# Performance work log

Measured on AMD Instinct MI355X. Metric: run time of the kernel, lower is better.

## Reference

```python
"""Hybrid diffusion / flow-matching backbone over latent tokens with an un-noised context prefix.

DEPTH interleaved layers: even layers use a bidirectional HGRN2 gated linear recurrence
(state expansion, chunkwise form), odd layers use a short gated convolution mixer
(y = W_out(B * conv3(C * xin))). Every layer is followed by a squared-ReLU MLP. Pre-RMSNorm
with adaLN shift/scale/gate from SiLU(c) for latent tokens and SiLU(c_ctx) for context tokens.
Context tokens pass through the same weights and read only context; latent recurrent scans
start from the final context state of their direction.

Inputs: x (B, SEQ, D), c (B, D), ctx (B, CTX_LEN, D), c_ctx (D,), per-layer weights.
Output: latent stream (B, SEQ, D) after a final RMSNorm.
"""
import jax, jax.numpy as jnp
from jax import lax

D_MODEL = 1024
BATCH = 4
SEQ = 8192
DEPTH = 4

GRID_W = 64
CTX_LEN = 256
N_MIXERS = 2
HGRN_HEAD_DIM = 128
HGRN_HEADS = D_MODEL // HGRN_HEAD_DIM
CHUNK = 64
CONV_WIDTH = 3
D_FF = 4 * D_MODEL
N_REC_LAYERS = (DEPTH + N_MIXERS - 1) // N_MIXERS
N_CONV_LAYERS = DEPTH // N_MIXERS
EPS = 1e-6


def _rmsnorm(x, gain):
    x32 = x.astype(jnp.float32)
    y = x32 * lax.rsqrt(jnp.mean(x32 * x32, axis=-1, keepdims=True) + EPS)
    return (y * gain.astype(jnp.float32)).astype(x.dtype)


def _modulate(h, shift, scale):
    return h * (1 + scale) + shift


def _mlp(h, w1, w2):
    return jnp.square(jax.nn.relu(h @ w1)) @ w2


def _heads(t):
    return t.reshape(*t.shape[:-1], HGRN_HEADS, HGRN_HEAD_DIM).astype(jnp.float32)


def _to_chunks(t):
    b, l, h, e = t.shape
    return t.reshape(b, l // CHUNK, CHUNK, h, e).transpose(1, 0, 3, 2, 4)


def _gla_chunkwise(q, k, v, g, s0):
    '''S_t = diag(exp(g_t)) S_{t-1} + k_t^T v_t ; o_t = q_t S_t.
    q, k, g: (B, L, H, K); v: (B, L, H, V); s0: (B, H, K, V). Returns o (B, L, H, V), S_L.'''
    bsz, l, h, _ = q.shape
    lower = jnp.tril(jnp.ones((CHUNK, CHUNK), dtype=bool))

    def step(s, blk):
        qb, kb, vb, gb = blk
        cum = jnp.cumsum(gb, axis=2)
        ref = cum[:, :, CHUNK // 2 - 1:CHUNK // 2]
        last = cum[:, :, -1:]
        o_inter = jnp.einsum('bhck,bhkv->bhcv', qb * jnp.exp(cum), s)
        scores = jnp.einsum('bhck,bhsk->bhcs', qb * jnp.exp(cum - ref), kb * jnp.exp(ref - cum))
        scores = jnp.where(lower, scores, 0.0)
        o_intra = jnp.einsum('bhcs,bhsv->bhcv', scores, vb)
        s_new = jnp.exp(last[:, :, 0, :, None]) * s + jnp.einsum(
            'bhsk,bhsv->bhkv', kb * jnp.exp(last - cum), vb)
        return s_new, o_inter + o_intra

    s_fin, o = lax.scan(step, s0, (_to_chunks(q), _to_chunks(k), _to_chunks(v), _to_chunks(g)))
    o = o.transpose(1, 0, 3, 2, 4).reshape(bsz, l, h, v.shape[-1])
    return o, s_fin


def _gla_final_state(k, v, g):
    cum = jnp.cumsum(g, axis=1)
    return jnp.einsum('blhk,blhv->bhkv', k * jnp.exp(cum[:, -1:] - cum), v)


def _flip(t, direction):
    return jnp.flip(t, axis=1) if direction == 1 else t


def _hgrn2_inputs(h, w_in, lb, with_query):
    n_parts = 5 if with_query else 3
    parts = jnp.split(h @ w_in[:, :n_parts * D_MODEL], n_parts, axis=-1)
    v = _heads(parts[2])
    dirs = []
    for d in range(2):
        lb_d = lb[d].reshape(HGRN_HEADS, HGRN_HEAD_DIM)
        f = lb_d + (1.0 - lb_d) * jax.nn.sigmoid(_heads(parts[d]))
        dirs.append((1.0 - f, jnp.log(f)))
    if with_query:
        return v, dirs, jax.nn.silu(_heads(parts[3])), parts[4]
    return v, dirs, None, None


def _hgrn2_readout(o, gate, gnorm, w_out, dtype):
    o = o * lax.rsqrt(jnp.mean(o * o, axis=-1, keepdims=True) + EPS)
    o = o * gnorm.astype(jnp.float32).reshape(HGRN_HEADS, HGRN_HEAD_DIM) * jax.nn.silu(_heads(gate))
    return o.reshape(*o.shape[:-2], D_MODEL).astype(dtype) @ w_out


def _hgrn2_mixer(h, hc, w_in, lb, gnorm, w_out, ctx_out):
    '''Bidirectional HGRN2. h: latent (B, L, D); hc: context (B, CTX_LEN, D).
    Each direction: context scan from zero, latent scan from that direction's final context state.'''
    v, dirs, q, gate = _hgrn2_inputs(h, w_in, lb, True)
    vc, dirs_c, qc, gate_c = _hgrn2_inputs(hc, w_in, lb, ctx_out)
    bsz = h.shape[0]
    o_dirs, oc_dirs = [], []
    for d in range(2):
        k, g = dirs[d]
        kc, gc = dirs_c[d]
        if ctx_out:
            s0 = jnp.zeros((bsz, HGRN_HEADS, HGRN_HEAD_DIM, HGRN_HEAD_DIM), jnp.float32)
            oc_d, s_ctx = _gla_chunkwise(_flip(qc, d), _flip(kc, d), _flip(vc, d), _flip(gc, d), s0)
            oc_dirs.append(_flip(oc_d, d))
        else:
            s_ctx = _gla_final_state(_flip(kc, d), _flip(vc, d), _flip(gc, d))
        o_d, _ = _gla_chunkwise(_flip(q, d), _flip(k, d), _flip(v, d), _flip(g, d), s_ctx)
        o_dirs.append(_flip(o_d, d))
    y = _hgrn2_readout(o_dirs[0] + o_dirs[1], gate, gnorm, w_out, h.dtype)
    yc = _hgrn2_readout(oc_dirs[0] + oc_dirs[1], gate_c, gnorm, w_out, hc.dtype) if ctx_out else None
    return y, yc


def _dwconv(z, w, b, axis):
    n = z.shape[axis]
    half = CONV_WIDTH // 2
    pad = [(0, 0)] * z.ndim
    pad[axis] = (half, half)
    zp = jnp.pad(z, pad)
    y = b
    for tap in range(CONV_WIDTH):
        y = y + w[tap] * lax.slice_in_dim(zp, tap, tap + n, axis=axis)
    return y


def _shortconv_mixer(h, w_in, w, b, w_out, axis):
    gate_b, gate_c, xin = jnp.split(h @ w_in, 3, axis=-1)
    return (gate_b * _dwconv(gate_c * xin, w, b, axis)) @ w_out


def setup_inputs(seed: int = 0) -> dict:
    key = jax.random.key(seed)
    ks = jax.random.split(key, 19)
    nrm = jax.random.normal
    f32 = jnp.float32
    d = D_MODEL
    return {
        'x': nrm(ks[0], (BATCH, SEQ, d), f32),
        'c': nrm(ks[1], (BATCH, d), f32),
        'ctx': nrm(ks[2], (BATCH, CTX_LEN, d), f32),
        'c_ctx': nrm(ks[3], (d,), f32),
        'ada_w': nrm(ks[4], (DEPTH, d, 6 * d), f32) * (0.5 * d ** -0.5),
        'ada_b': 0.02 * nrm(ks[5], (DEPTH, 6 * d), f32),
        'norm1': 1.0 + 0.02 * nrm(ks[6], (DEPTH, d), f32),
        'norm2': 1.0 + 0.02 * nrm(ks[7], (DEPTH, d), f32),
        'norm_f': 1.0 + 0.02 * nrm(ks[8], (d,), f32),
        'mlp_w1': nrm(ks[9], (DEPTH, d, D_FF), f32) * d ** -0.5,
        'mlp_w2': nrm(ks[10], (DEPTH, D_FF, d), f32) * D_FF ** -0.5,
        'hgrn_w_in': nrm(ks[11], (N_REC_LAYERS, d, 5 * d), f32) * d ** -0.5,
        'hgrn_lb': nrm(ks[12], (2, N_REC_LAYERS, d), f32),
        'hgrn_gnorm': 1.0 + 0.02 * nrm(ks[13], (N_REC_LAYERS, d), f32),
        'hgrn_w_out': nrm(ks[14], (N_REC_LAYERS, d, d), f32) * d ** -0.5,
        'conv_w_in': nrm(ks[15], (N_CONV_LAYERS, d, 3 * d), f32) * d ** -0.5,
        'conv_w': nrm(ks[16], (N_CONV_LAYERS, CONV_WIDTH, d), f32) * CONV_WIDTH ** -0.5,
        'conv_b': 0.02 * nrm(ks[17], (N_CONV_LAYERS, d), f32),
        'conv_w_out': nrm(ks[18], (N_CONV_LAYERS, d, d), f32) * d ** -0.5,
    }


def reference(x, c, ctx, c_ctx, ada_w, ada_b, norm1, norm2, norm_f, mlp_w1, mlp_w2,
              hgrn_w_in, hgrn_lb, hgrn_gnorm, hgrn_w_out, conv_w_in, conv_w, conv_b, conv_w_out):
    bsz, seq, _ = x.shape
    rows = seq // GRID_W
    lb_p = jax.nn.softmax(hgrn_lb.astype(jnp.float32), axis=1)
    lower_bounds = jnp.cumsum(lb_p, axis=1) - lb_p[:, :1]
    silu_c = jax.nn.silu(c)
    silu_cc = jax.nn.silu(c_ctx)
    last_rec = ((DEPTH - 1) // N_MIXERS) * N_MIXERS
    x_ctx = ctx
    for i in range(DEPTH):
        j = i // N_MIXERS
        recurrent = i % N_MIXERS == 0
        ctx_live = i < last_rec
        sh1, sc1, g1, sh2, sc2, g2 = jnp.split((silu_c @ ada_w[i] + ada_b[i])[:, None, :], 6, axis=-1)
        h = _modulate(_rmsnorm(x, norm1[i]), sh1, sc1)
        if ctx_live or recurrent:
            csh1, csc1, cg1, csh2, csc2, cg2 = jnp.split(silu_cc @ ada_w[i] + ada_b[i], 6)
            hc = _modulate(_rmsnorm(x_ctx, norm1[i]), csh1, csc1)
        if recurrent:
            y, yc = _hgrn2_mixer(h, hc, hgrn_w_in[j], lower_bounds[:, j], hgrn_gnorm[j],
                                 hgrn_w_out[j], ctx_live)
        else:
            axis = 2 if j % 2 == 0 else 1
            y = _shortconv_mixer(h.reshape(bsz, rows, GRID_W, D_MODEL), conv_w_in[j], conv_w[j],
                                 conv_b[j], conv_w_out[j], axis).reshape(bsz, seq, D_MODEL)
            yc = _shortconv_mixer(hc, conv_w_in[j], conv_w[j], conv_b[j], conv_w_out[j], 1) if ctx_live else None
        x = x + g1 * y
        x = x + g2 * _mlp(_modulate(_rmsnorm(x, norm2[i]), sh2, sc2), mlp_w1[i], mlp_w2[i])
        if ctx_live:
            x_ctx = x_ctx + cg1 * yc
            x_ctx = x_ctx + cg2 * _mlp(_modulate(_rmsnorm(x_ctx, norm2[i]), csh2, csc2), mlp_w1[i], mlp_w2[i])
    return _rmsnorm(x, norm_f)
```

## Files before the change

kernel.hip:

```cpp
#include <hip/hip_runtime.h>
#include <hip/hip_cooperative_groups.h>
#include <cstdio>
namespace cg = cooperative_groups;

#define LAS __attribute__((address_space(3)))
typedef unsigned short bf16_t;
typedef short bf16x8 __attribute__((ext_vector_type(8)));
typedef float f32x4 __attribute__((ext_vector_type(4)));
typedef unsigned u32x4 __attribute__((ext_vector_type(4)));
typedef unsigned u32x2 __attribute__((ext_vector_type(2)));
typedef float f32x2 __attribute__((ext_vector_type(2)));

constexpr int DM = 1024, NB = 4, SEQ = 8192, CTXL = 256, DFF = 4096;
constexpr int ML = NB * SEQ;
constexpr int MC = NB * CTXL;
constexpr int MT = ML + MC;
constexpr float EPS = 1e-6f;

constexpr size_t WS_X = 0;
constexpr size_t WS_Z = WS_X + (size_t)MT * DM * 4;
constexpr size_t WS_WIN = WS_Z + (size_t)MT * 5120 * 2;
constexpr size_t WS_WOUT = WS_WIN + (size_t)5120 * 1024 * 2;
constexpr size_t WS_W1 = WS_WOUT + (size_t)1024 * 1024 * 2;
constexpr size_t WS_W2 = WS_W1 + (size_t)4096 * 1024 * 2;
constexpr size_t WS_DB = WS_W2 + (size_t)4096 * 1024 * 2;
constexpr size_t WS_MOD = WS_DB + (size_t)2048 * 128 * 4;
constexpr size_t WS_LB = WS_MOD + (size_t)4 * 5 * 6144 * 4;
constexpr size_t WS_BAR = WS_LB + (size_t)2 * 2 * 1024 * 4;
constexpr size_t WS_END = WS_BAR + (size_t)3456 * 4;

constexpr int LDS_MAIN = 131072;
constexpr int LDS_BYTES = LDS_MAIN + 16;

struct Params { const float* in[19]; float* out; unsigned char* ws; };

__device__ __forceinline__ float bf2f(bf16_t b) { return __uint_as_float(((unsigned)b) << 16); }
__device__ __forceinline__ bf16_t f2bf(float f) { unsigned u = __float_as_uint(f); u += 0x7FFFu + ((u >> 16) & 1u); return (bf16_t)(u >> 16); }
typedef __bf16 bf16v2_t __attribute__((ext_vector_type(2)));
__device__ __forceinline__ unsigned pk2(float lo, float hi) { const f32x2 v = {lo, hi}; const bf16v2_t r = __builtin_convertvector(v, bf16v2_t); return __builtin_bit_cast(unsigned, r); }
__device__ __forceinline__ float sigmoidf_(float z) { return __builtin_amdgcn_rcpf(1.0f + __expf(-z)); }
__device__ __forceinline__ float siluf_(float z) { return z * __builtin_amdgcn_rcpf(1.0f + __expf(-z)); }

namespace pg8 {
constexpr int BM = 256, BK = 64, HALF = 128, HTB = HALF * BK * 2, NXCD = 8, WGM = 8;
__device__ __forceinline__ int lds_byte(int r, int c) { const int st = (r >> 4) * 2 + (c >> 5), rr = r & 15, cc = c & 31, ob = rr * 64 + cc * 2; return st * 1024 + (ob ^ (((ob >> 9) & 1) << 5)); }
__device__ __forceinline__ void stage_rc(int b, int& R, int& C) { const int st = b / 1024, sb = b % 1024, swz = sb ^ (((sb >> 9) & 1) << 5); R = (st >> 1) * 16 + swz / 64; C = (st & 1) * 32 + (swz % 64) / 2; }
__device__ __forceinline__ int perm32(int rho) { const int n = rho >> 4, i = rho & 15; return 8 * (i >> 2) + 4 * n + (i & 3); }

struct Unit { int pm, pn; };
struct Gemm { const bf16_t* A; const bf16_t* Bt; int M, N, K, lda; };

struct StaticOrder {
    int nM, nN, nwg, G, c;
    __device__ void init(int M, int N, int G_, int c_) { nM = M / BM; nN = N / BM; nwg = nM * nN; G = G_; c = c_; }
    __device__ bool next(int i, Unit& u) const {
        const long L = (long)i * G + c; if (L >= nwg) return false;
        int wgid = (int)L; { const int q = nwg / NXCD, r = nwg % NXCD, xcd = wgid % NXCD, off = wgid / NXCD; wgid = (xcd < r ? xcd * (q + 1) : r * (q + 1) + (xcd - r) * q) + off; }
        const int nig = WGM * nN, gid = wgid / nig, fm = gid * WGM, gsz = (nM - fm) < WGM ? (nM - fm) : WGM;
        u.pm = fm + ((wgid % nig) % gsz); u.pn = (wgid % nig) / gsz; return true;
    }
};

template <class Epi>
__device__ __forceinline__ void gemm_phase(LAS unsigned char* lds, const Gemm g, const StaticOrder& S, const Epi& E) {
    int tid_ = threadIdx.x; asm volatile("" : "+v"(tid_));
    const int tid = tid_, wid = __builtin_amdgcn_readfirstlane(tid >> 6), lane = tid & 63, wr = wid >> 2, wc = wid & 3, fr = lane & 15, fq = lane >> 4;
    const int K = g.K, nt = K / BK, lda = g.lda;
    unsigned voffA[2], voffB[2];
#pragma unroll
    for (int i = 0; i < 2; ++i) { int R, C; stage_rc(tid * 16 + i * 8192, R, C); const int Rb = Epi::PERM ? ((R & ~31) + perm32(R & 31)) : R;
        voffA[i] = (unsigned)(R * lda + C) * 2u; voffB[i] = (unsigned)(Rb * K + C) * 2u; }
    const size_t kstep = (size_t)(BK * 2);
    const size_t hstepA = (size_t)HALF * lda * 2, hstepB = (size_t)HALF * K * 2;
    const size_t tstepA = 2 * hstepA, tstepB = 2 * hstepB;
    const unsigned ldsw = (unsigned)wid * 1024u;
    const int aoff = lds_byte(wr * 64 + fr, fq * 8), boff = lds_byte(wc * 32 + fr, fq * 8);
#define PG8_SA(b, h) (((b) * 2 + (h)) * HTB)
#define PG8_SB(b, h) ((4 + (b) * 2 + (h)) * HTB)
#define PG8_STAGE(bufoff, gbase, voff) do { _Pragma("unroll") for (int _i = 0; _i < 2; ++_i) \
        __builtin_amdgcn_global_load_lds((const unsigned*)((const char*)(gbase) + (voff)[_i]), (LAS unsigned*)(lds + (bufoff) + ldsw + _i * 8192), 16, 0, 0); } while (0)
#define PG8_LDA(dst, b, h) do { _Pragma("unroll") for (int m = 0; m < 4; ++m) _Pragma("unroll") for (int k = 0; k < 2; ++k) dst[m][k] = *(const LAS bf16x8*)(lds + PG8_SA(b, h) + aoff + m * 2048 + k * 1024); } while (0)
#define PG8_LDB(dst, b, h) do { _Pragma("unroll") for (int n = 0; n < 2; ++n) _Pragma("unroll") for (int k = 0; k < 2; ++k) dst[n][k] = *(const LAS bf16x8*)(lds + PG8_SB(b, h) + boff + n * 2048 + k * 1024); } while (0)
#define PG8_MMA(ai, bj, At, Bt) do { __builtin_amdgcn_s_setprio(1); _Pragma("unroll") for (int m = 0; m < 4; ++m) _Pragma("unroll") for (int n = 0; n < 2; ++n) _Pragma("unroll") for (int k = 0; k < 2; ++k) \
        acc[ai][bj][m][n] = __builtin_amdgcn_mfma_f32_16x16x32_bf16(Bt[n][k], At[m][k], acc[ai][bj][m][n], 0, 0, 0); __builtin_amdgcn_s_setprio(0); } while (0)
#define PG8_WAIT_V(n) asm volatile("s_waitcnt vmcnt(" #n ")" ::: "memory")
#define PG8_WAIT_L(n) asm volatile("s_waitcnt lgkmcnt(" #n ")" ::: "memory")
#define PG8_BAR __builtin_amdgcn_s_barrier()
#define PG8_SCHED __builtin_amdgcn_sched_barrier(0)
    Unit cur, nxt; int ui = 0;
    if (!S.next(0, cur)) return;
    f32x4 acc[2][2][4][2];
#pragma unroll
    for (int a = 0; a < 2; ++a)
#pragma unroll
        for (int b = 0; b < 2; ++b)
#pragma unroll
            for (int m = 0; m < 4; ++m)
#pragma unroll
                for (int n = 0; n < 2; ++n) acc[a][b][m][n] = (f32x4){0.f, 0.f, 0.f, 0.f};
    bf16x8 At[4][2], B0[2][2], B1[2][2];
    const char* cA = (const char*)g.A + (size_t)cur.pm * tstepA; const char* cB = (const char*)g.Bt + (size_t)cur.pn * tstepB;
    PG8_STAGE(PG8_SB(0, 0), cB, voffB); PG8_STAGE(PG8_SA(0, 0), cA, voffA); PG8_STAGE(PG8_SB(0, 1), cB + hstepB, voffB); PG8_STAGE(PG8_SA(0, 1), cA + hstepA, voffA);
    if (wr == 1) PG8_BAR;
    PG8_WAIT_V(4); PG8_BAR;
    PG8_STAGE(PG8_SB(1, 0), cB + kstep, voffB); PG8_STAGE(PG8_SA(1, 0), cA + kstep, voffA); PG8_STAGE(PG8_SB(1, 1), cB + hstepB + kstep, voffB);
    PG8_WAIT_V(6); PG8_BAR;
    for (;;) {
        const bool has_next = S.next(ui + 1, nxt);
        const char* nA = has_next ? (const char*)g.A + (size_t)nxt.pm * tstepA : cA; const char* nB = has_next ? (const char*)g.Bt + (size_t)nxt.pn * tstepB : cB;
        for (int t = 0; t < nt; t += 2) {
            const bool last = (t == nt - 2);
            const char* a1 = cA + (size_t)(t + 1) * kstep;
            const char* a2 = last ? nA : cA + (size_t)(t + 2) * kstep; const char* b2 = last ? nB : cB + (size_t)(t + 2) * kstep;
            const char* a3 = a2 + kstep; const char* b3 = b2 + kstep;
            PG8_LDB(B0, 0, 0); PG8_SCHED; PG8_LDA(At, 0, 0); PG8_STAGE(PG8_SA(1, 1), a1 + hstepA, voffA);
            PG8_WAIT_L(8); PG8_BAR; PG8_WAIT_L(0); PG8_MMA(0, 0, At, B0); PG8_BAR; PG8_SCHED;
            PG8_LDB(B1, 0, 1); PG8_STAGE(PG8_SB(0, 0), b2, voffB);
            PG8_BAR; PG8_WAIT_L(0); PG8_MMA(0, 1, At, B1); PG8_BAR;
            PG8_LDA(At, 0, 1); PG8_STAGE(PG8_SA(0, 0), a2, voffA);
            PG8_BAR; PG8_WAIT_L(0); PG8_MMA(1, 0, At, B0); PG8_BAR; PG8_SCHED;
            PG8_STAGE(PG8_SB(0, 1), b2 + hstepB, voffB);
            PG8_WAIT_V(6); PG8_BAR; PG8_MMA(1, 1, At, B1); PG8_BAR;
            PG8_LDB(B0, 1, 0); PG8_SCHED; PG8_LDA(At, 1, 0); PG8_STAGE(PG8_SA(0, 1), a2 + hstepA, voffA);
            PG8_WAIT_L(8); PG8_BAR; PG8_WAIT_L(0); PG8_MMA(0, 0, At, B0); PG8_BAR; PG8_SCHED;
            PG8_LDB(B1, 1, 1); PG8_STAGE(PG8_SB(1, 0), b3, voffB);
            PG8_BAR; PG8_WAIT_L(0); PG8_MMA(0, 1, At, B1); PG8_BAR;
            PG8_LDA(At, 1, 1); PG8_STAGE(PG8_SA(1, 0), a3, voffA);
            PG8_BAR; PG8_WAIT_L(0); PG8_MMA(1, 0, At, B0); PG8_BAR; PG8_SCHED;
            PG8_STAGE(PG8_SB(1, 1), b3 + hstepB, voffB);
            PG8_WAIT_V(6); PG8_BAR; PG8_MMA(1, 1, At, B1); PG8_BAR;
        }
        E(acc, cur, wr, wc, fr, fq);
        if (!has_next) break;
#pragma unroll
        for (int a = 0; a < 2; ++a)
#pragma unroll
            for (int b = 0; b < 2; ++b)
#pragma unroll
                for (int m = 0; m < 4; ++m)
#pragma unroll
                    for (int n = 0; n < 2; ++n) acc[a][b][m][n] = (f32x4){0.f, 0.f, 0.f, 0.f};
        cur = nxt; cA = nA; cB = nB; ++ui;
    }
    PG8_WAIT_V(0);
    if (wr == 0) PG8_BAR;
    PG8_BAR;
#undef PG8_SA
#undef PG8_SB
#undef PG8_STAGE
#undef PG8_LDA
#undef PG8_LDB
#undef PG8_MMA
#undef PG8_WAIT_V
#undef PG8_WAIT_L
#undef PG8_BAR
#undef PG8_SCHED
}
}

struct EpiHgrnIn {
    static constexpr bool PERM = true;
    bf16_t* Z; const float* lbv;
    __device__ __forceinline__ void operator()(const f32x4 (&acc)[2][2][4][2], const pg8::Unit& u, int wr, int wc, int fr, int fq) const {
        const int part = u.pn >> 2;
        const int row0 = u.pm * 256 + wr * 64 + fr, col0 = u.pn * 256 + wc * 32 + 8 * fq;
        f32x4 lb[2][2];
#pragma unroll
        for (int bj = 0; bj < 2; ++bj)
#pragma unroll
            for (int n = 0; n < 2; ++n) lb[bj][n] = (part < 2) ? *(const f32x4*)(lbv + col0 + bj * 128 + 4 * n) : (f32x4){0.f, 0.f, 0.f, 0.f};
#pragma unroll
        for (int ai = 0; ai < 2; ++ai)
#pragma unroll
            for (int m = 0; m < 4; ++m) {
                bf16_t* rowp = Z + (size_t)(row0 + ai * 128 + m * 16) * 5120 + col0;
#pragma unroll
                for (int bj = 0; bj < 2; ++bj) {
                    float o[8];
#pragma unroll
                    for (int n = 0; n < 2; ++n)
#pragma unroll
                        for (int j = 0; j < 4; ++j) {
                            const float z = acc[ai][bj][m][n][j]; float r;
                            if (part < 2) { const float l = lb[bj][n][j]; const float f = l + (1.0f - l) * sigmoidf_(z); r = __logf(fmaxf(f, 1e-30f)); }
                            else if (part == 2) r = z;
                            else r = siluf_(z);
                            o[n * 4 + j] = r;
                        }
                    u32x4 w; w.x = pk2(o[0], o[1]); w.y = pk2(o[2], o[3]); w.z = pk2(o[4], o[5]); w.w = pk2(o[6], o[7]);
                    *(u32x4*)(rowp + bj * 128) = w;
                }
            }
    }
};
struct EpiConvIn {
    static constexpr bool PERM = true;
    bf16_t* Z;
    __device__ __forceinline__ void operator()(const f32x4 (&acc)[2][2][4][2], const pg8::Unit& u, int wr, int wc, int fr, int fq) const {
        const int row0 = u.pm * 256 + wr * 64 + fr;
        if (u.pn < 4) {
            const int col0 = u.pn * 256 + wc * 32 + 8 * fq;
#pragma unroll
            for (int ai = 0; ai < 2; ++ai)
#pragma unroll
                for (int m = 0; m < 4; ++m) {
                    bf16_t* rowp = Z + (size_t)(row0 + ai * 128 + m * 16) * 2048 + col0;
#pragma unroll
                    for (int bj = 0; bj < 2; ++bj) {
                        const f32x4 v0 = acc[ai][bj][m][0], v1 = acc[ai][bj][m][1];
                        u32x4 w; w.x = pk2(v0[0], v0[1]); w.y = pk2(v0[2], v0[3]); w.z = pk2(v1[0], v1[1]); w.w = pk2(v1[2], v1[3]);
                        *(u32x4*)(rowp + bj * 128) = w;
                    }
                }
        } else {
            const int col0 = 1024 + (u.pn - 4) * 128 + wc * 32 + 8 * fq;
#pragma unroll
            for (int ai = 0; ai < 2; ++ai)
#pragma unroll
                for (int m = 0; m < 4; ++m) {
                    bf16_t* rowp = Z + (size_t)(row0 + ai * 128 + m * 16) * 2048 + col0;
                    const f32x4 v0 = acc[ai][0][m][0] * acc[ai][1][m][0], v1 = acc[ai][0][m][1] * acc[ai][1][m][1];
                    u32x4 w; w.x = pk2(v0[0], v0[1]); w.y = pk2(v0[2], v0[3]); w.z = pk2(v1[0], v1[1]); w.w = pk2(v1[2], v1[3]);
                    *(u32x4*)rowp = w;
                }
        }
    }
};
struct EpiRelu2 {
    static constexpr bool PERM = true;
    bf16_t* Z;
    __device__ __forceinline__ void operator()(const f32x4 (&acc)[2][2][4][2], const pg8::Unit& u, int wr, int wc, int fr, int fq) const {
        const int row0 = u.pm * 256 + wr * 64 + fr, col0 = u.pn * 256 + wc * 32 + 8 * fq;
#pragma unroll
        for (int ai = 0; ai < 2; ++ai)
#pragma unroll
            for (int m = 0; m < 4; ++m) {
                bf16_t* rowp = Z + (size_t)(row0 + ai * 128 + m * 16) * 4096 + col0;
#pragma unroll
                for (int bj = 0; bj < 2; ++bj) {
                    float o[8];
#pragma unroll
                    for (int n = 0; n < 2; ++n)
#pragma unroll
                        for (int j = 0; j < 4; ++j) { const float z = fmaxf(acc[ai][bj][m][n][j], 0.f); o[n * 4 + j] = z * z; }
                    u32x4 w; w.x = pk2(o[0], o[1]); w.y = pk2(o[2], o[3]); w.z = pk2(o[4], o[5]); w.w = pk2(o[6], o[7]);
                    *(u32x4*)(rowp + bj * 128) = w;
                }
            }
    }
};
struct EpiResid {
    static constexpr bool PERM = false;
    float* X; const float* resL; const float* resC; const float* gate;
    __device__ __forceinline__ void operator()(const f32x4 (&acc)[2][2][4][2], const pg8::Unit& u, int wr, int wc, int fr, int fq) const {
        const int row0 = u.pm * 256 + wr * 64 + fr, col0 = u.pn * 256 + wc * 32 + 4 * fq;
        const int bb = u.pm < 128 ? (u.pm >> 5) : 4;
        const float* gp = gate + (size_t)bb * 6144 + col0;
        f32x4 gv[2][2];
#pragma unroll
        for (int bj = 0; bj < 2; ++bj)
#pragma unroll
            for (int n = 0; n < 2; ++n) gv[bj][n] = *(const f32x4*)(gp + bj * 128 + n * 16);
#pragma unroll
        for (int ai = 0; ai < 2; ++ai)
#pragma unroll
            for (int m = 0; m < 4; ++m) {
                const int row = row0 + ai * 128 + m * 16;
                const float* rp = (row < ML ? resL + (size_t)row * DM : resC + (size_t)(row - ML) * DM) + col0;
                float* xp = X + (size_t)row * DM + col0;
#pragma unroll
                for (int bj = 0; bj < 2; ++bj)
#pragma unroll
                    for (int n = 0; n < 2; ++n) {
                        const f32x4 r = *(const f32x4*)(rp + bj * 128 + n * 16);
                        *(f32x4*)(xp + bj * 128 + n * 16) = r + gv[bj][n] * acc[ai][bj][m][n];
                    }
            }
    }
};

__device__ __forceinline__ void phase_ada(const Params& p, LAS unsigned char* lds, float* mods, float* lbv) {
    int tid_ = threadIdx.x; asm volatile("" : "+v"(tid_)); const int tid = tid_;
    LAS float* s = (LAS float*)lds;
    LAS float* red = s + 5 * 1024;
    const float* c = p.in[1]; const float* cc = p.in[3];
    for (int i = tid; i < 5 * 1024; i += 512) { const int bb = i >> 10, k = i & 1023; const float v = bb < 4 ? c[bb * 1024 + k] : cc[k]; s[i] = siluf_(v); }
    __syncthreads();
    const int col = tid & 63, ks = tid >> 6;
    for (int item = blockIdx.x; item < 4 * 96; item += gridDim.x) {
        const int l = item / 96, n0 = (item % 96) * 64;
        const float* W = p.in[4] + (size_t)l * 1024 * 6144 + n0 + col;
        float a0 = 0.f, a1 = 0.f, a2 = 0.f, a3 = 0.f, a4 = 0.f;
#pragma unroll 8
        for (int k = ks * 128; k < ks * 128 + 128; ++k) {
            const float w = W[(size_t)k * 6144];
            a0 += s[k] * w; a1 += s[1024 + k] * w; a2 += s[2048 + k] * w; a3 += s[3072 + k] * w; a4 += s[4096 + k] * w;
        }
        red[(ks * 5 + 0) * 64 + col] = a0; red[(ks * 5 + 1) * 64 + col] = a1; red[(ks * 5 + 2) * 64 + col] = a2; red[(ks * 5 + 3) * 64 + col] = a3; red[(ks * 5 + 4) * 64 + col] = a4;
        __syncthreads();
        if (tid < 320) {
            const int bb = tid >> 6; float t = 0.f;
#pragma unroll
            for (int q = 0; q < 8; ++q) t += red[(q * 5 + bb) * 64 + col];
            mods[(size_t)(l * 5 + bb) * 6144 + n0 + col] = t + p.in[5][l * 6144 + n0 + col];
        }
        __syncthreads();
    }
    if (blockIdx.x == 0) {
        const float* hl = p.in[12];
        for (int i = tid; i < 2 * 1024; i += 512) {
            const int d = i >> 10, ch = i & 1023;
            const float a = hl[(d * 2 + 0) * 1024 + ch], b = hl[(d * 2 + 1) * 1024 + ch];
            const float m = fmaxf(a, b), ea = __expf(a - m), eb = __expf(b - m);
            lbv[(0 * 2 + d) * 1024 + ch] = 0.f;
            lbv[(1 * 2 + d) * 1024 + ch] = eb / (ea + eb);
        }
    }
}

__device__ __forceinline__ void cvt_tile(const float* src, int ld, int Kdim, bf16_t* dst, int ntile, int ktile, int mapmode, LAS float* T) {
    int tid_ = threadIdx.x; asm volatile("" : "+v"(tid_)); const int tid = tid_;
    const int n0 = ntile * 64, k0 = ktile * 64;
    int sc0 = n0;
    if (mapmode && n0 >= 1024) { const int t = (n0 - 1024) >> 8, w = (n0 - 1024) & 255; sc0 = (w < 128) ? 1024 + 128 * t + w : 2048 + 128 * t + (w - 128); }
    {
        const int kk = tid >> 3, n8 = (tid & 7) * 8;
        const float* sp = src + (size_t)(k0 + kk) * ld + sc0 + n8;
        const f32x4 a = *(const f32x4*)sp, b = *(const f32x4*)(sp + 4);
        LAS float* tp = T + kk * 65 + n8;
        tp[0] = a[0]; tp[1] = a[1]; tp[2] = a[2]; tp[3] = a[3]; tp[4] = b[0]; tp[5] = b[1]; tp[6] = b[2]; tp[7] = b[3];
    }
    __syncthreads();
    {
        const int nn = tid >> 3, k8 = (tid & 7) * 8;
        float v[8];
#pragma unroll
        for (int i = 0; i < 8; ++i) v[i] = T[(k8 + i) * 65 + nn];
        u32x4 w; w.x = pk2(v[0], v[1]); w.y = pk2(v[2], v[3]); w.z = pk2(v[4], v[5]); w.w = pk2(v[6], v[7]);
        *(u32x4*)(dst + (size_t)(n0 + nn) * Kdim + k0 + k8) = w;
    }
    __syncthreads();
}
__device__ __forceinline__ void phase_cvt(const Params& p, LAS unsigned char* lds, int L) {
    const int j = L >> 1; const bool rec = (L & 1) == 0;
    const int Nin = rec ? 5120 : 3072;
    const float* win = rec ? p.in[11] + (size_t)j * 1024 * 5120 : p.in[15] + (size_t)j * 1024 * 3072;
    const float* wout = rec ? p.in[14] + (size_t)j * 1024 * 1024 : p.in[18] + (size_t)j * 1024 * 1024;
    const float* w1 = p.in[9] + (size_t)L * 1024 * 4096;
    const float* w2 = p.in[10] + (size_t)L * 4096 * 1024;
    bf16_t* Win_t = (bf16_t*)(p.ws + WS_WIN); bf16_t* Wout_t = (bf16_t*)(p.ws + WS_WOUT); bf16_t* W1_t = (bf16_t*)(p.ws + WS_W1); bf16_t* W2_t = (bf16_t*)(p.ws + WS_W2);
    const int t0 = (Nin / 64) * 16, t1 = t0 + 256, t2 = t1 + 1024, t3 = t2 + 1024;
    LAS float* T = (LAS float*)lds;
    for (int it = blockIdx.x; it < t3; it += gridDim.x) {
        if (it < t0) cvt_tile(win, Nin, 1024, Win_t, it >> 4, it & 15, rec ? 0 : 1, T);
        else if (it < t1) { const int q = it - t0; cvt_tile(wout, 1024, 1024, Wout_t, q >> 4, q & 15, 0, T); }
        else if (it < t2) { const int q = it - t1; cvt_tile(w1, 4096, 1024, W1_t, q >> 4, q & 15, 0, T); }
        else { const int q = it - t2; cvt_tile(w2, 1024, 4096, W2_t, q >> 6, q & 63, 0, T); }
    }
}

__device__ __forceinline__ void phase_norm(const float* srcL, const float* srcC, int M, const float* gain, const float* mod, int shoff, int scoff, bf16_t* HA) {
    int tid_ = threadIdx.x; asm volatile("" : "+v"(tid_));
    const int lane = tid_ & 63, gw = blockIdx.x * 8 + (tid_ >> 6), nw = gridDim.x * 8;
    for (int r = gw; r < M; r += nw) {
        const float* xr = r < ML ? srcL + (size_t)r * DM : srcC + (size_t)(r - ML) * DM;
        const int bb = r < ML ? (r >> 13) : 4;
        const float* mp = mod + (size_t)bb * 6144;
        f32x4 v[4]; float ss = 0.f;
#pragma unroll
        for (int i = 0; i < 4; ++i) { v[i] = *(const f32x4*)(xr + i * 256 + lane * 4); ss += v[i][0] * v[i][0] + v[i][1] * v[i][1] + v[i][2] * v[i][2] + v[i][3] * v[i][3]; }
#pragma unroll
        for (int o = 32; o >= 1; o >>= 1) ss += __shfl_xor(ss, o);
        const float rstd = rsqrtf(ss * (1.0f / DM) + EPS);
#pragma unroll
        for (int i = 0; i < 4; ++i) {
            const int col = i * 256 + lane * 4;
            const f32x4 g = *(const f32x4*)(gain + col), sc = *(const f32x4*)(mp + scoff + col), sh = *(const f32x4*)(mp + shoff + col);
            float h[4];
#pragma unroll
            for (int q = 0; q < 4; ++q) h[q] = (v[i][q] * rstd * g[q]) * (1.0f + sc[q]) + sh[q];
            u32x2 w; w.x = pk2(h[0], h[1]); w.y = pk2(h[2], h[3]);
            *(u32x2*)(HA + (size_t)r * DM + col) = w;
        }
    }
}
__device__ __forceinline__ void phase_final(const float* X, const float* gain, float* out) {
    int tid_ = threadIdx.x; asm volatile("" : "+v"(tid_));
    const int lane = tid_ & 63, gw = blockIdx.x * 8 + (tid_ >> 6), nw = gridDim.x * 8;
    for (int r = gw; r < ML; r += nw) {
        const float* xr = X + (size_t)r * DM;
        f32x4 v[4]; float ss = 0.f;
#pragma unroll
        for (int i = 0; i < 4; ++i) { v[i] = *(const f32x4*)(xr + i * 256 + lane * 4); ss += v[i][0] * v[i][0] + v[i][1] * v[i][1] + v[i][2] * v[i][2] + v[i][3] * v[i][3]; }
#pragma unroll
        for (int o = 32; o >= 1; o >>= 1) ss += __shfl_xor(ss, o);
        const float rstd = rsqrtf(ss * (1.0f / DM) + EPS);
#pragma unroll
        for (int i = 0; i < 4; ++i) {
            const int col = i * 256 + lane * 4;
            const f32x4 g = *(const f32x4*)(gain + col);
            *(f32x4*)(out + (size_t)r * DM + col) = v[i] * rstd * g;
        }
    }
}

__device__ __forceinline__ void phase_conv(const bf16_t* Z, const float* cw, const float* cb, int axis_rows, int M, bf16_t* HA) {
    int tid_ = threadIdx.x; asm volatile("" : "+v"(tid_));
    const int gt = blockIdx.x * 512 + tid_, nth = gridDim.x * 512;
    for (int it = gt; it < M * 128; it += nth) {
        const int r = it >> 7, c8 = (it & 127) * 8;
        int dlt; bool hasp, hasn;
        if (r < ML) {
            const int t = r & (SEQ - 1);
            if (axis_rows) { dlt = 64; const int gr = t >> 6; hasp = gr > 0; hasn = gr < 127; }
            else { dlt = 1; const int gc = t & 63; hasp = gc > 0; hasn = gc < 63; }
        } else { dlt = 1; const int t = (r - ML) & (CTXL - 1); hasp = t > 0; hasn = t < CTXL - 1; }
        const bf16_t* up = Z + (size_t)r * 2048 + 1024 + c8;
        const u32x4 uc = *(const u32x4*)up;
        u32x4 upv = (u32x4){0u, 0u, 0u, 0u}, unv = (u32x4){0u, 0u, 0u, 0u};
        if (hasp) upv = *(const u32x4*)(up - (size_t)dlt * 2048);
        if (hasn) unv = *(const u32x4*)(up + (size_t)dlt * 2048);
        const u32x4 gb = *(const u32x4*)(Z + (size_t)r * 2048 + c8);
        float o[8];
#pragma unroll
        for (int q = 0; q < 8; ++q) {
            const unsigned sh = (q & 1) * 16;
            const float u0 = __uint_as_float(((upv[q >> 1] >> sh) & 0xFFFFu) << 16), u1 = __uint_as_float(((uc[q >> 1] >> sh) & 0xFFFFu) << 16), u2 = __uint_as_float(((unv[q >> 1] >> sh) & 0xFFFFu) << 16);
            const float g = __uint_as_float(((gb[q >> 1] >> sh) & 0xFFFFu) << 16);
            const int ch = c8 + q;
            o[q] = g * (cb[ch] + cw[ch] * u0 + cw[1024 + ch] * u1 + cw[2048 + ch] * u2);
        }
        u32x4 w; w.x = pk2(o[0], o[1]); w.y = pk2(o[2], o[3]); w.z = pk2(o[4], o[5]); w.w = pk2(o[6], o[7]);
        *(u32x4*)(HA + (size_t)r * DM + c8) = w;
    }
}

constexpr int G_QT = 0, G_KT = 17408, G_KTT = 34816, G_VTT = 53248, G_PP = 71680, G_STT = 80896, G_TOT = 115712, G_SSQ = 119808;
constexpr int PQ = 136, PT = 72;

__device__ __forceinline__ f32x4 mfma16(bf16x8 a, bf16x8 b, f32x4 c) { return __builtin_amdgcn_mfma_f32_16x16x32_bf16(a, b, c, 0, 0, 0); }
#define LBAR() do { asm volatile("s_waitcnt lgkmcnt(0)" ::: "memory"); __builtin_amdgcn_s_barrier(); asm volatile("" ::: "memory"); } while (0)
__device__ __forceinline__ float bflo(unsigned u) { return __uint_as_float(u << 16); }
__device__ __forceinline__ float bfhi(unsigned u) { return __uint_as_float(u & 0xFFFF0000u); }

struct GlaPF { unsigned g[8], v[8], q[8]; };
template <bool OUT>
__device__ __forceinline__ void gla_prefetch(GlaPF& pf, const bf16_t* Z, int row0, int gcol  , int h, int tid) {
    const bf16_t* zr = Z + (size_t)(row0 + (tid >> 6) * 8) * 5120 + h * 128 + 2 * (tid & 63);
#pragma unroll
    for (int i = 0; i < 8; ++i) {
        pf.g[i] = *(const unsigned*)(zr + (size_t)i * 5120 + gcol);
        pf.v[i] = *(const unsigned*)(zr + (size_t)i * 5120 + 2048);
        if (OUT) pf.q[i] = *(const unsigned*)(zr + (size_t)i * 5120 + 3072);
    }
}

// ... 286 lines not shown
__device__ __forceinline__ unsigned xb_xcc_id() { return (unsigned)__builtin_amdgcn_s_getreg((3 << 11) | 20) & 0xFu; }
#define XB_SPIN(cond, bar) do { unsigned _sp = 0; while (cond) { __builtin_amdgcn_s_sleep(1); \
    if ((++_sp & 255u) == 0u) { if (xb_ld(&(bar)[XB_TMO])) break; if (_sp > XB_SPIN_CAP) { atomicAdd(&(bar)[XB_TMO], 1u); break; } } } } while (0)
struct XcdBarrier { unsigned* bar; unsigned x; volatile LAS unsigned* st; };
__device__ __forceinline__ XcdBarrier xcd_barrier_post(unsigned* bar, volatile LAS unsigned* st) {
    XcdBarrier b; b.bar = bar; b.x = xb_xcc_id(); b.st = st;
    if (threadIdx.x == 0) (void)xb_add(&bar[XB_XCNT(b.x)], 1u);
    return b;
}
__device__ __forceinline__ void xcd_barrier_complete(unsigned* bar, unsigned x, unsigned& nloc, unsigned& nx) {
    const unsigned G = gridDim.x * gridDim.y * gridDim.z;
    unsigned sum, cnt, mine, sp = 0u;
    for (;;) {
        sum = 0u; cnt = 0u; mine = 0u;
#pragma unroll
        for (unsigned j = 0; j < 16; ++j) { const unsigned c = xb_ld(&bar[XB_XCNT(j)]); sum += c; cnt += (c > 0u) ? 1u : 0u; mine = (j == x) ? c : mine; }
        if (sum == G) break;
        __builtin_amdgcn_s_sleep(1);
        if ((++sp & 255u) == 0u) { if (xb_ld(&bar[XB_TMO])) break; if (sp > XB_SPIN_CAP) { atomicAdd(&bar[XB_TMO], 1u); break; } }
    }
    nloc = mine > 0u ? mine : 1u; nx = cnt > 0u ? cnt : 1u;
}
__device__ __forceinline__ void xcd_barrier(const XcdBarrier& b) {
    asm volatile("s_waitcnt vmcnt(0)" ::: "memory");
    __syncthreads();
    if (threadIdx.x == 0) {
        unsigned* bar = b.bar;
        __builtin_amdgcn_s_waitcnt(0);
        unsigned nloc = b.st[0], nx = b.st[1];
        if (nloc == 0u) { xcd_barrier_complete(bar, b.x, nloc, nx); b.st[0] = nloc; b.st[1] = nx; }
        const unsigned old = xb_add(&bar[XB_XSUB(b.x)], 1u);
        const unsigned gen = old / nloc;
        if (old + 1u == (gen + 1u) * nloc) {
            __builtin_amdgcn_fence(__ATOMIC_RELEASE, "agent");
            asm volatile("s_waitcnt vmcnt(0)" ::: "memory");
            const unsigned og = xb_add(&bar[XB_TOP], 1u);
            const unsigned tg = og / nx;
            if (og + 1u == (tg + 1u) * nx) xb_add(&bar[XB_TOPGEN], 1u);
            else XB_SPIN(xb_ld(&bar[XB_TOPGEN]) == tg, bar);
            __builtin_amdgcn_fence(__ATOMIC_ACQUIRE, "agent");
            xb_add(&bar[XB_XGEN(b.x)], 1u);
            asm volatile("s_waitcnt vmcnt(0)" ::: "memory");
        } else {
            XB_SPIN(xb_ld(&bar[XB_XGEN(b.x)]) == gen, bar);
            __builtin_amdgcn_fence(__ATOMIC_ACQUIRE, "agent");
            asm volatile("s_waitcnt vmcnt(0)" ::: "memory");
        }
    }
    __syncthreads();
}

__global__ void __launch_bounds__(512, 2) mega_fwd(Params p) {
    extern __shared__ __attribute__((aligned(16))) unsigned char lds_raw[];
    LAS unsigned char* lds = (LAS unsigned char*)lds_raw;
    cg::grid_group grid = cg::this_grid();
    unsigned char* ws = p.ws;
    float* X = (float*)(ws + WS_X); bf16_t* Z = (bf16_t*)(ws + WS_Z);
    bf16_t* Win_t = (bf16_t*)(ws + WS_WIN); bf16_t* Wout_t = (bf16_t*)(ws + WS_WOUT); bf16_t* W1_t = (bf16_t*)(ws + WS_W1); bf16_t* W2_t = (bf16_t*)(ws + WS_W2);
    float* Dbuf = (float*)(ws + WS_DB); float* mods = (float*)(ws + WS_MOD); float* lbv = (float*)(ws + WS_LB);
    bf16_t* HA = (bf16_t*)p.out;
    float* Sbuf = p.out;
    const int G = gridDim.x, bx = blockIdx.x;

    volatile LAS unsigned* xst = (volatile LAS unsigned*)(lds + LDS_MAIN);
    if (threadIdx.x == 0) { xst[0] = 0u; xst[1] = 0u; }
    __syncthreads();
    const XcdBarrier xbar = xcd_barrier_post((unsigned*)(ws + WS_BAR), xst);
    phase_ada(p, lds, mods, lbv);
    grid.sync();

#pragma unroll 1
    for (int L = 0; L < 4; ++L) {
        const bool rec = (L & 1) == 0; const int j = L >> 1;
        const float* modL = mods + (size_t)L * 5 * 6144;
        const int Mmix_in = (L < 3) ? MT : ML;
        const int Mlive = (L < 2) ? MT : ML;
#pragma unroll 1
        for (int s = 0; s < 2; ++s) {
            if (s == 0) phase_cvt(p, lds, L);
            {
                const float* srcL = (L == 0 && s == 0) ? p.in[0] : X;
                const float* srcC = (L == 0 && s == 0) ? p.in[2] : X + (size_t)ML * DM;
                const float* gain = (s == 0 ? p.in[6] : p.in[7]) + L * 1024;
                phase_norm(srcL, srcC, s == 0 ? Mmix_in : Mlive, gain, modL, s == 0 ? 0 : 3 * 1024, s == 0 ? 1024 : 4 * 1024, HA);
            }
            xcd_barrier(xbar);
            pg8::Gemm g; const float* gate; const float* resL; const float* resC;
            if (s == 0) {
                if (rec) {
                    { pg8::Gemm gi{HA, Win_t, Mmix_in, 5120, 1024, 1024}; pg8::StaticOrder S; S.init(gi.M, gi.N, G, bx);
                      EpiHgrnIn E{Z, lbv + (size_t)j * 2048}; pg8::gemm_phase<EpiHgrnIn>(lds, gi, S, E); }
                    xcd_barrier(xbar);
                    phase_gla1(lds, Z, Sbuf, Dbuf);
                    xcd_barrier(xbar);
                    phase_gla2(Sbuf, Dbuf);
                    xcd_barrier(xbar);
                    phase_gla3(lds, Z, Sbuf, p.in[13] + j * 1024, L < 2 ? 1 : 0);
                    xcd_barrier(xbar);
                    g = pg8::Gemm{Z + 1024, Wout_t, Mlive, 1024, 1024, 5120};
                } else {
                    { pg8::Gemm gi{HA, Win_t, Mmix_in, 3072, 1024, 1024}; pg8::StaticOrder S; S.init(gi.M, gi.N, G, bx);
                      EpiConvIn E{Z}; pg8::gemm_phase<EpiConvIn>(lds, gi, S, E); }
                    xcd_barrier(xbar);
                    phase_conv(Z, p.in[16] + (size_t)j * 3 * 1024, p.in[17] + j * 1024, j & 1, Mlive, HA);
                    xcd_barrier(xbar);
                    g = pg8::Gemm{HA, Wout_t, Mlive, 1024, 1024, 1024};
                }
                gate = modL + 2 * 1024;
                resL = (L == 0) ? p.in[0] : X; resC = (L == 0) ? p.in[2] : X + (size_t)ML * DM;
            } else {
                { pg8::Gemm gi{HA, W1_t, Mlive, 4096, 1024, 1024}; pg8::StaticOrder S; S.init(gi.M, gi.N, G, bx);
                  EpiRelu2 E{Z}; pg8::gemm_phase<EpiRelu2>(lds, gi, S, E); }
                xcd_barrier(xbar);
                g = pg8::Gemm{Z, W2_t, Mlive, 1024, 4096, 4096};
                gate = modL + 5 * 1024;
                resL = X; resC = X + (size_t)ML * DM;
            }
            { pg8::StaticOrder S; S.init(g.M, g.N, G, bx); EpiResid E{X, resL, resC, gate}; pg8::gemm_phase<EpiResid>(lds, g, S, E); }
            xcd_barrier(xbar);
        }
    }
    phase_final(X, p.in[8], p.out);
}

extern "C" void kernel_launch(void* const* d_in, const int* in_sizes, int n_in, void* d_out, int out_size, void* d_ws, size_t ws_size, hipStream_t stream) {
    static int grid = 0;
    if (grid == 0) {
        if (n_in != 19 || out_size != ML * DM || ws_size < WS_END) { fprintf(stderr, "kernel_launch: unexpected shapes / workspace (n_in %d out %d ws %zu need %zu)\n", n_in, out_size, ws_size, (size_t)WS_END); grid = -1; return; }
        int dev = 0, cus = 0, per_cu = 0;
        if (hipGetDevice(&dev) != hipSuccess || hipDeviceGetAttribute(&cus, hipDeviceAttributeMultiprocessorCount, dev) != hipSuccess) { grid = -1; return; }
        if (hipFuncSetAttribute((const void*)mega_fwd, hipFuncAttributeMaxDynamicSharedMemorySize, LDS_BYTES) != hipSuccess) { fprintf(stderr, "kernel_launch: hipFuncSetAttribute failed\n"); grid = -1; return; }
        if (hipOccupancyMaxActiveBlocksPerMultiprocessor(&per_cu, (const void*)mega_fwd, 512, LDS_BYTES) != hipSuccess || per_cu < 1) { fprintf(stderr, "kernel_launch: occupancy query failed (%d)\n", per_cu); per_cu = 1; (void)hipGetLastError(); }
        grid = cus * per_cu;
    }
    if (grid < 0) return;
    if (hipMemsetAsync((char*)d_ws + WS_BAR, 0, XCD_BAR_WORDS * 4, stream) != hipSuccess) { fprintf(stderr, "kernel_launch: memset failed\n"); return; }
    Params p{};
    for (int i = 0; i < 19; ++i) p.in[i] = (const float*)d_in[i];
    p.out = (float*)d_out; p.ws = (unsigned char*)d_ws;
    void* args[] = {&p};
    hipError_t e = hipLaunchCooperativeKernel((const void*)mega_fwd, dim3(grid), dim3(512), args, LDS_BYTES, stream);
    if (e != hipSuccess) fprintf(stderr, "cooperative launch failed: %s (grid %d)\n", hipGetErrorString(e), grid);
}
```

Before: 5.999 ms.

## Split-K the context rows of output GEMMs and fold partials into next norm

The context-token rows of the mixer-out and MLP-down GEMMs (the M tiles at index 128 and above) are now computed as four K-split work units appended after the latent tiles. Their fp32 partials go to a new workspace buffer. The following norm phase sums the partials, applies the gate, adds the residual and writes X back. This spreads the context tail across more workgroups so the last GEMM wave is less imbalanced, at the cost of extra partial-sum traffic and more epilogue logic in the norm phase.

New measurement: 5.762 ms. 4.0% less time.

```diff
diff --git a/kernel.hip b/kernel.hip
--- a/kernel.hip
+++ b/kernel.hip
@@ -27,7 +27,8 @@
 constexpr size_t WS_MOD = WS_DB + (size_t)2048 * 128 * 4;
 constexpr size_t WS_LB = WS_MOD + (size_t)4 * 5 * 6144 * 4;
 constexpr size_t WS_BAR = WS_LB + (size_t)2 * 2 * 1024 * 4;
-constexpr size_t WS_END = WS_BAR + (size_t)3456 * 4;
+constexpr size_t WS_P = WS_BAR + (size_t)3456 * 4 + 128;
+constexpr size_t WS_END = WS_P + (size_t)4 * 1024 * 1024 * 4;
 
 constexpr int LDS_MAIN = 131072;
 constexpr int LDS_BYTES = LDS_MAIN + 16;
@@ -47,31 +48,36 @@
 __device__ __forceinline__ void stage_rc(int b, int& R, int& C) { const int st = b / 1024, sb = b % 1024, swz = sb ^ (((sb >> 9) & 1) << 5); R = (st >> 1) * 16 + swz / 64; C = (st & 1) * 32 + (swz % 64) / 2; }
 __device__ __forceinline__ int perm32(int rho) { const int n = rho >> 4, i = rho & 15; return 8 * (i >> 2) + 4 * n + (i & 3); }
 
-struct Unit { int pm, pn; };
-struct Gemm { const bf16_t* A; const bf16_t* Bt; int M, N, K, lda; };
+struct Unit { int pm, pn, ks, nt; };
+struct Gemm { const bf16_t* A; const bf16_t* Bt; int M, N, K, lda, ldb; };
 
 struct StaticOrder {
-    int nM, nN, nwg, G, c;
-    __device__ void init(int M, int N, int G_, int c_) { nM = M / BM; nN = N / BM; nwg = nM * nN; G = G_; c = c_; }
+    int nM, nN, nwg, G, c, ntk, nctx, ksb;
+    __device__ void init(int M, int N, int K, int G_, int c_, int nctx_ = 0) { nM = M / BM; nN = N / BM; nwg = nM * nN; G = G_; c = c_; ntk = K / BK; nctx = nctx_; ksb = (K / 4) * 2; }
     __device__ bool next(int i, Unit& u) const {
-        const long L = (long)i * G + c; if (L >= nwg) return false;
+        const long L = (long)i * G + c;
+        if (L >= nwg) {
+            const int t = (int)(L - nwg); if (t >= nctx) return false;
+            u.ks = t >> 4; u.pm = 128 + ((t & 15) >> 2); u.pn = t & 3; u.nt = ntk >> 2; return true;
+        }
         int wgid = (int)L; { const int q = nwg / NXCD, r = nwg % NXCD, xcd = wgid % NXCD, off = wgid / NXCD; wgid = (xcd < r ? xcd * (q + 1) : r * (q + 1) + (xcd - r) * q) + off; }
         const int nig = WGM * nN, gid = wgid / nig, fm = gid * WGM, gsz = (nM - fm) < WGM ? (nM - fm) : WGM;
-        u.pm = fm + ((wgid % nig) % gsz); u.pn = (wgid % nig) / gsz; return true;
+        u.pm = fm + ((wgid % nig) % gsz); u.pn = (wgid % nig) / gsz; u.ks = 0; u.nt = ntk; return true;
     }
 };
 
-template <class Epi>
-__device__ __forceinline__ void gemm_phase(LAS unsigned char* lds, const Gemm g, const StaticOrder& S, const Epi& E) {
+template <class Epi, class Sched>
+__device__ __forceinline__ void gemm_phase(LAS unsigned char* lds, const Gemm g, const Sched& S, const Epi& E) {
     int tid_ = threadIdx.x; asm volatile("" : "+v"(tid_));
     const int tid = tid_, wid = __builtin_amdgcn_readfirstlane(tid >> 6), lane = tid & 63, wr = wid >> 2, wc = wid & 3, fr = lane & 15, fq = lane >> 4;
-    const int K = g.K, nt = K / BK, lda = g.lda;
+    const int lda = g.lda, ldb = g.ldb;
     unsigned voffA[2], voffB[2];
 #pragma unroll
     for (int i = 0; i < 2; ++i) { int R, C; stage_rc(tid * 16 + i * 8192, R, C); const int Rb = Epi::PERM ? ((R & ~31) + perm32(R & 31)) : R;
-        voffA[i] = (unsigned)(R * lda + C) * 2u; voffB[i] = (unsigned)(Rb * K + C) * 2u; }
+        voffA[i] = (unsigned)(R * lda + C) * 2u; voffB[i] = (unsigned)(Rb * ldb + C) * 2u; }
     const size_t kstep = (size_t)(BK * 2);
-    const size_t hstepA = (size_t)HALF * lda * 2, hstepB = (size_t)HALF * K * 2;
+    const size_t hstepA = (size_t)HALF * lda * 2, hstepB = (size_t)HALF * ldb * 2;
+    const size_t ksb = (size_t)S.ksb;
     const size_t tstepA = 2 * hstepA, tstepB = 2 * hstepB;
     const unsigned ldsw = (unsigned)wid * 1024u;
     const int aoff = lds_byte(wr * 64 + fr, fq * 8), boff = lds_byte(wc * 32 + fr, fq * 8);
@@ -99,7 +105,7 @@
 #pragma unroll
                 for (int n = 0; n < 2; ++n) acc[a][b][m][n] = (f32x4){0.f, 0.f, 0.f, 0.f};
     bf16x8 At[4][2], B0[2][2], B1[2][2];
-    const char* cA = (const char*)g.A + (size_t)cur.pm * tstepA; const char* cB = (const char*)g.Bt + (size_t)cur.pn * tstepB;
+    const char* cA = (const char*)g.A + (size_t)cur.pm * tstepA + (size_t)cur.ks * ksb; const char* cB = (const char*)g.Bt + (size_t)cur.pn * tstepB + (size_t)cur.ks * ksb;
     PG8_STAGE(PG8_SB(0, 0), cB, voffB); PG8_STAGE(PG8_SA(0, 0), cA, voffA); PG8_STAGE(PG8_SB(0, 1), cB + hstepB, voffB); PG8_STAGE(PG8_SA(0, 1), cA + hstepA, voffA);
     if (wr == 1) PG8_BAR;
     PG8_WAIT_V(4); PG8_BAR;
@@ -107,7 +113,8 @@
     PG8_WAIT_V(6); PG8_BAR;
     for (;;) {
         const bool has_next = S.next(ui + 1, nxt);
-        const char* nA = has_next ? (const char*)g.A + (size_t)nxt.pm * tstepA : cA; const char* nB = has_next ? (const char*)g.Bt + (size_t)nxt.pn * tstepB : cB;
+        const char* nA = has_next ? (const char*)g.A + (size_t)nxt.pm * tstepA + (size_t)nxt.ks * ksb : cA; const char* nB = has_next ? (const char*)g.Bt + (size_t)nxt.pn * tstepB + (size_t)nxt.ks * ksb : cB;
+        const int nt = cur.nt;
         for (int t = 0; t < nt; t += 2) {
             const bool last = (t == nt - 2);
             const char* a1 = cA + (size_t)(t + 1) * kstep;
@@ -249,12 +256,31 @@
             }
     }
 };
+struct EpiCtxPartial {
+    static constexpr bool PERM = false;
+    float* P;
+    __device__ __forceinline__ void operator()(const f32x4 (&acc)[2][2][4][2], const pg8::Unit& u, int wr, int wc, int fr, int fq) const {
+        const int row0 = (u.pm - 128) * 256 + wr * 64 + fr, col0 = u.pn * 256 + wc * 32 + 4 * fq;
+        float* pp0 = P + ((size_t)u.ks * 1024 + row0) * DM + col0;
+#pragma unroll
+        for (int ai = 0; ai < 2; ++ai)
+#pragma unroll
+            for (int m = 0; m < 4; ++m) {
+                float* pp = pp0 + (size_t)(ai * 128 + m * 16) * DM;
+#pragma unroll
+                for (int bj = 0; bj < 2; ++bj)
+#pragma unroll
+                    for (int n = 0; n < 2; ++n) *(f32x4*)(pp + bj * 128 + n * 16) = acc[ai][bj][m][n];
+            }
+    }
+};
 struct EpiResid {
     static constexpr bool PERM = false;
-    float* X; const float* resL; const float* resC; const float* gate;
+    float* X; const float* resL; const float* resC; const float* gate; float* P;
     __device__ __forceinline__ void operator()(const f32x4 (&acc)[2][2][4][2], const pg8::Unit& u, int wr, int wc, int fr, int fq) const {
+        if (u.pm >= 128) { EpiCtxPartial EP{P}; EP(acc, u, wr, wc, fr, fq); return; }
         const int row0 = u.pm * 256 + wr * 64 + fr, col0 = u.pn * 256 + wc * 32 + 4 * fq;
-        const int bb = u.pm < 128 ? (u.pm >> 5) : 4;
+        const int bb = u.pm >> 5;
         const float* gp = gate + (size_t)bb * 6144 + col0;
         f32x4 gv[2][2];
 #pragma unroll
@@ -359,7 +385,7 @@
     }
 }
 
-__device__ __forceinline__ void phase_norm(const float* srcL, const float* srcC, int M, const float* gain, const float* mod, int shoff, int scoff, bf16_t* HA) {
+__device__ __forceinline__ void phase_norm(const float* srcL, const float* srcC, int M, const float* gain, const float* mod, int shoff, int scoff, bf16_t* HA, float* Xcopy  , const float* P  , const float* pgate, float* Xw) {
     int tid_ = threadIdx.x; asm volatile("" : "+v"(tid_));
     const int lane = tid_ & 63, gw = blockIdx.x * 8 + (tid_ >> 6), nw = gridDim.x * 8;
     for (int r = gw; r < M; r += nw) {
@@ -368,10 +394,25 @@
         const float* mp = mod + (size_t)bb * 6144;
         f32x4 v[4]; float ss = 0.f;
 #pragma unroll
-        for (int i = 0; i < 4; ++i) { v[i] = *(const f32x4*)(xr + i * 256 + lane * 4); ss += v[i][0] * v[i][0] + v[i][1] * v[i][1] + v[i][2] * v[i][2] + v[i][3] * v[i][3]; }
+        for (int i = 0; i < 4; ++i) v[i] = *(const f32x4*)(xr + i * 256 + lane * 4);
+        if (P != nullptr && r >= ML) {
+#pragma unroll
+            for (int i = 0; i < 4; ++i) {
+                const int col = i * 256 + lane * 4; const float* pp = P + (size_t)(r - ML) * DM + col;
+                const f32x4 sum = (*(const f32x4*)pp + *(const f32x4*)(pp + (size_t)1024 * DM)) + (*(const f32x4*)(pp + (size_t)2048 * DM) + *(const f32x4*)(pp + (size_t)3072 * DM));
+                v[i] += *(const f32x4*)(pgate + col) * sum;
+                *(f32x4*)(Xw + (size_t)r * DM + col) = v[i];
+            }
+        }
+#pragma unroll
+        for (int i = 0; i < 4; ++i) ss += v[i][0] * v[i][0] + v[i][1] * v[i][1] + v[i][2] * v[i][2] + v[i][3] * v[i][3];
 #pragma unroll
         for (int o = 32; o >= 1; o >>= 1) ss += __shfl_xor(ss, o);
         const float rstd = rsqrtf(ss * (1.0f / DM) + EPS);
+        if (Xcopy != nullptr && r >= ML) {
+#pragma unroll
+            for (int i = 0; i < 4; ++i) *(f32x4*)(Xcopy + (size_t)r * DM + i * 256 + lane * 4) = v[i];
+        }
 #pragma unroll
         for (int i = 0; i < 4; ++i) {
             const int col = i * 256 + lane * 4;
@@ -824,14 +865,16 @@
                 const float* srcL = (L == 0 && s == 0) ? p.in[0] : X;
                 const float* srcC = (L == 0 && s == 0) ? p.in[2] : X + (size_t)ML * DM;
                 const float* gain = (s == 0 ? p.in[6] : p.in[7]) + L * 1024;
-                phase_norm(srcL, srcC, s == 0 ? Mmix_in : Mlive, gain, modL, s == 0 ? 0 : 3 * 1024, s == 0 ? 1024 : 4 * 1024, HA);
+                phase_norm(srcL, srcC, s == 0 ? Mmix_in : Mlive, gain, modL, s == 0 ? 0 : 3 * 1024, s == 0 ? 1024 : 4 * 1024, HA, (L == 0 && s == 0) ? X : nullptr,
+                           ((s == 1 && L < 2) || (s == 0 && (L == 1 || L == 2))) ? (const float*)(ws + WS_P) : nullptr,
+                           s == 1 ? modL + 4 * 6144 + 2 * 1024 : mods + (size_t)((L > 0 ? L - 1 : 0) * 5 + 4) * 6144 + 5 * 1024, X);
             }
             xcd_barrier(xbar);
             pg8::Gemm g; const float* gate; const float* resL; const float* resC;
             if (s == 0) {
                 if (rec) {
-                    { pg8::Gemm gi{HA, Win_t, Mmix_in, 5120, 1024, 1024}; pg8::StaticOrder S; S.init(gi.M, gi.N, G, bx);
-                      EpiHgrnIn E{Z, lbv + (size_t)j * 2048}; pg8::gemm_phase<EpiHgrnIn>(lds, gi, S, E); }
+                    { pg8::Gemm gi{HA, Win_t, Mmix_in, 5120, 1024, 1024, 1024}; pg8::StaticOrder S; S.init(gi.M, gi.N, gi.K, G, bx);
+                      EpiHgrnIn E{Z, lbv + (size_t)j * 2048}; pg8::gemm_phase<EpiHgrnIn, pg8::StaticOrder>(lds, gi, S, E); }
                     xcd_barrier(xbar);
                     phase_gla1(lds, Z, Sbuf, Dbuf);
                     xcd_barrier(xbar);
@@ -839,26 +882,26 @@
                     xcd_barrier(xbar);
                     phase_gla3(lds, Z, Sbuf, p.in[13] + j * 1024, L < 2 ? 1 : 0);
                     xcd_barrier(xbar);
-                    g = pg8::Gemm{Z + 1024, Wout_t, Mlive, 1024, 1024, 5120};
+                    g = pg8::Gemm{Z + 1024, Wout_t, ML, 1024, 1024, 5120, 1024};
                 } else {
-                    { pg8::Gemm gi{HA, Win_t, Mmix_in, 3072, 1024, 1024}; pg8::StaticOrder S; S.init(gi.M, gi.N, G, bx);
-                      EpiConvIn E{Z}; pg8::gemm_phase<EpiConvIn>(lds, gi, S, E); }
+                    { pg8::Gemm gi{HA, Win_t, Mmix_in, 3072, 1024, 1024, 1024}; pg8::StaticOrder S; S.init(gi.M, gi.N, gi.K, G, bx);
+                      EpiConvIn E{Z}; pg8::gemm_phase<EpiConvIn, pg8::StaticOrder>(lds, gi, S, E); }
                     xcd_barrier(xbar);
                     phase_conv(Z, p.in[16] + (size_t)j * 3 * 1024, p.in[17] + j * 1024, j & 1, Mlive, HA);
                     xcd_barrier(xbar);
-                    g = pg8::Gemm{HA, Wout_t, Mlive, 1024, 1024, 1024};
+                    g = pg8::Gemm{HA, Wout_t, ML, 1024, 1024, 1024, 1024};
                 }
                 gate = modL + 2 * 1024;
                 resL = (L == 0) ? p.in[0] : X; resC = (L == 0) ? p.in[2] : X + (size_t)ML * DM;
             } else {
-                { pg8::Gemm gi{HA, W1_t, Mlive, 4096, 1024, 1024}; pg8::StaticOrder S; S.init(gi.M, gi.N, G, bx);
-                  EpiRelu2 E{Z}; pg8::gemm_phase<EpiRelu2>(lds, gi, S, E); }
+                { pg8::Gemm gi{HA, W1_t, Mlive, 4096, 1024, 1024, 1024}; pg8::StaticOrder S; S.init(gi.M, gi.N, gi.K, G, bx);
+                  EpiRelu2 E{Z}; pg8::gemm_phase<EpiRelu2, pg8::StaticOrder>(lds, gi, S, E); }
                 xcd_barrier(xbar);
-                g = pg8::Gemm{Z, W2_t, Mlive, 1024, 4096, 4096};
+                g = pg8::Gemm{Z, W2_t, ML, 1024, 4096, 4096, 4096};
                 gate = modL + 5 * 1024;
                 resL = X; resC = X + (size_t)ML * DM;
             }
-            { pg8::StaticOrder S; S.init(g.M, g.N, G, bx); EpiResid E{X, resL, resC, gate}; pg8::gemm_phase<EpiResid>(lds, g, S, E); }
+            { pg8::StaticOrder S; S.init(g.M, g.N, g.K, G, bx, L < 2 ? 64 : 0); EpiResid E{X, resL, resC, gate, (float*)(ws + WS_P)}; pg8::gemm_phase<EpiResid, pg8::StaticOrder>(lds, g, S, E); }
             xcd_barrier(xbar);
         }
     }
```
